# Kernel tuning notes

Measured on AMD Instinct MI355X. Metric: run time of the kernel, lower is better.

Reference implementation:

```python
import math
import jax
import jax.numpy as jnp
from jax import lax
import numpy as np

D_MODEL = 1024
BATCH = 16
SEQ = 2048
DEPTH = 2
DEC_BATCH = 2
DEC_SEQ = 16384

BRANCH_W = 512
N_BRANCH = 3
HY_W = BRANCH_W
HY_ORDER = 2
HY_SHORT = 3
HY_EMB = 33
HY_FILTER_HIDDEN = 64
HY_FAST_PCT = 0.3
HY_SLOW_PCT = 1.5
HY_TARGET = 1e-2
MLA_HEADS = 4
MLA_NOPE = 128
MLA_ROPE = 64
MLA_V = 128
MLA_Q_LORA = 256
MLA_KV_LORA = 128
ROPE_THETA = 10000.0
Q_BLOCK = 128
GDN_HEADS = 4
GDN_DK = 128
GDN_DV = 128
GDN_CONV = 3
GDN_CHUNK = 64
D_FF = -(-8 * D_MODEL // (3 * 256)) * 256
NORM_EPS = 1e-6

IN_SIZES = (
    (HY_ORDER + 1) * HY_W,
    MLA_Q_LORA,
    MLA_KV_LORA + MLA_ROPE,
    GDN_HEADS * (2 * GDN_DK + GDN_DV),
    GDN_HEADS * GDN_DV,
    2 * GDN_HEADS,
    2 * GDN_HEADS,
    N_BRANCH * D_MODEL,
)
D_IN = sum(IN_SIZES)


def rms_norm(x, g):
    xf = x.astype(jnp.float32)
    y = xf * lax.rsqrt(jnp.mean(xf * xf, axis=-1, keepdims=True) + NORM_EPS)
    return (y * g.astype(jnp.float32)).astype(x.dtype)


def centred_dwconv(x, w):
    k = w.shape[0]
    p = k // 2
    L = x.shape[1]
    xp = jnp.pad(x, ((0, 0), (p, p), (0, 0)))
    out = xp[:, 0:L] * w[0]
    for i in range(1, k):
        out = out + xp[:, i:i + L] * w[i]
    return out


def hyena_filter_bank(L, w1, b1, freq, w2, b2, w3):
    f32 = jnp.float32
    t = jnp.linspace(0.0, 1.0, L, dtype=f32)[:, None]
    bands = (HY_EMB - 1) // 2
    wpos = (2.0 * math.pi / L) * jnp.arange(L, dtype=f32)[:, None]
    fr = jnp.linspace(1e-4, bands - 1, bands, dtype=f32)[None, :]
    feats = jnp.concatenate([t, jnp.cos(fr * wpos), -jnp.sin(fr * wpos)], axis=-1)
    freq = freq.astype(f32)
    h = jnp.sin(freq * (feats @ w1.astype(f32) + b1.astype(f32)))
    h = jnp.sin(freq * (h @ w2.astype(f32) + b2.astype(f32)))
    h = (h @ w3.astype(f32)).reshape(L, HY_ORDER, 2, HY_W)
    deltas = jnp.abs(jnp.linspace(math.log(HY_TARGET) / HY_SLOW_PCT,
                                  math.log(HY_TARGET) / HY_FAST_PCT, HY_W, dtype=f32))
    h = h * jnp.exp(-t * deltas)[:, None, None, :]
    fwd = h[:, :, 0]
    bwd = h[1:, :, 1][::-1]
    kern = jnp.concatenate([fwd, jnp.zeros((1, HY_ORDER, HY_W), f32), bwd], axis=0)
    kern = kern / jnp.sum(jnp.abs(kern), axis=0, keepdims=True)
    return jnp.fft.rfft(kern, axis=0)


def hyena_mixer(u, conv_w, conv_b, w1, b1, freq, w2, b2, w3, skip):
    L = u.shape[1]
    u = (centred_dwconv(u, conv_w) + conv_b).astype(jnp.float32)
    x1, x2, v = jnp.split(u, 3, axis=-1)
    kf = hyena_filter_bank(L, w1, b1, freq, w2, b2, w3)
    z = v
    for o, gate in enumerate((x1, x2)):
        zf = jnp.fft.rfft(z, n=2 * L, axis=1)
        conv = jnp.fft.irfft(zf * kf[None, :, o], n=2 * L, axis=1)[:, :L]
        z = gate * (conv + skip[o].astype(jnp.float32) * z)
    return z


def rope_tables(L):
    half = MLA_ROPE // 2
    inv = ROPE_THETA ** (-jnp.arange(half, dtype=jnp.float32) / half)
    ang = jnp.arange(L, dtype=jnp.float32)[:, None] * inv[None, :]
    return jnp.cos(ang), jnp.sin(ang)


def apply_rope(x, cos, sin):
    x1, x2 = jnp.split(x, 2, axis=-1)
    return jnp.concatenate([x1 * cos - x2 * sin, x2 * cos + x1 * sin], axis=-1).astype(x.dtype)


def mla_mixer(q_lat, kv_lat, q_norm, wq_b, kv_norm, wkv_b):
    B, L, _ = q_lat.shape
    q = (rms_norm(q_lat, q_norm) @ wq_b).reshape(B, L, MLA_HEADS, MLA_NOPE + MLA_ROPE)
    q_nope, q_pe = q[..., :MLA_NOPE], q[..., MLA_NOPE:]
    c_kv, k_pe = kv_lat[..., :MLA_KV_LORA], kv_lat[..., MLA_KV_LORA:]
    kv = (rms_norm(c_kv, kv_norm) @ wkv_b).reshape(B, L, MLA_HEADS, MLA_NOPE + MLA_V)
    k_nope, v = kv[..., :MLA_NOPE], kv[..., MLA_NOPE:]
    cos, sin = rope_tables(L)
    q_pe = apply_rope(q_pe, cos[:, None, :], sin[:, None, :])
    k_pe = apply_rope(k_pe, cos, sin)
    scale = (MLA_NOPE + MLA_ROPE) ** -0.5
    nblk = L // Q_BLOCK
    qn_b = jnp.moveaxis(q_nope.reshape(B, nblk, Q_BLOCK, MLA_HEADS, MLA_NOPE), 1, 0)
    qp_b = jnp.moveaxis(q_pe.reshape(B, nblk, Q_BLOCK, MLA_HEADS, MLA_ROPE), 1, 0)

    def attend(args):
        qn, qp = args
        s = (jnp.einsum('bqhd,bkhd->bhqk', qn, k_nope)
             + jnp.einsum('bqhr,bkr->bhqk', qp, k_pe))
        p = jax.nn.softmax(s.astype(jnp.float32) * scale, axis=-1).astype(v.dtype)
        return jnp.einsum('bhqk,bkhd->bqhd', p, v)

    o = lax.map(attend, (qn_b, qp_b))
    return jnp.moveaxis(o, 0, 1).reshape(B, L, MLA_HEADS * MLA_V)


def l2_normalise(x):
    return x * lax.rsqrt(jnp.sum(x * x, axis=-1, keepdims=True) + NORM_EPS)


def chunk_gated_delta(q, k, v, g, beta):
    B, L, H, DK = q.shape
    DV = v.shape[-1]
    C = GDN_CHUNK
    N = L // C

    def chunks(t):
        return jnp.swapaxes(t.reshape(B, N, C, H, t.shape[-1]), 2, 3)

    q, k, v = chunks(q), chunks(k), chunks(v)
    g = jnp.swapaxes(g.reshape(B, N, C, H), 2, 3)
    beta = jnp.swapaxes(beta.reshape(B, N, C, H), 2, 3)
    gc = jnp.cumsum(g, axis=-1)
    idx = jnp.arange(C)
    causal = idx[:, None] >= idx[None, :]
    strict = idx[:, None] > idx[None, :]
    decay_mask = jnp.exp(jnp.where(causal, gc[..., :, None] - gc[..., None, :], -jnp.inf))
    kb = k * beta[..., None]
    vb = v * beta[..., None]
    a_strict = jnp.where(strict, jnp.einsum('bnhid,bnhjd->bnhij', kb, k) * decay_mask, 0.0)
    m = a_strict + jnp.eye(C, dtype=q.dtype)
    rhs = jnp.concatenate([vb, kb * jnp.exp(gc)[..., None]], axis=-1)
    sol = lax.linalg.triangular_solve(m, rhs, left_side=True, lower=True, unit_diagonal=True)
    u, w = sol[..., :DV], sol[..., DV:]
    attn_qk = jnp.einsum('bnhid,bnhjd->bnhij', q, k) * decay_mask
    q_dec = q * jnp.exp(gc)[..., None]
    k_dec = k * jnp.exp(gc[..., -1:] - gc)[..., None]
    chunk_decay = jnp.exp(gc[..., -1])

    def step(S, xs):
        w_c, u_c, qd, kd, aqk, dec = xs
        v_new = u_c - jnp.einsum('bhcd,bhde->bhce', w_c, S)
        o = jnp.einsum('bhcd,bhde->bhce', qd, S) + jnp.einsum('bhij,bhje->bhie', aqk, v_new)
        S = S * dec[..., None, None] + jnp.einsum('bhcd,bhce->bhde', kd, v_new)
        return S, o

    xs = tuple(jnp.moveaxis(t, 1, 0) for t in (w, u, q_dec, k_dec, attn_qk, chunk_decay))
    S0 = jnp.zeros((B, H, DK, DV), q.dtype)
    _, o = lax.scan(step, S0, xs)
    return jnp.transpose(o, (1, 0, 3, 2, 4)).reshape(B, L, H, DV)


def gdn_mixer(qkv, z, b_raw, a_raw, conv_w, a_log, dt_bias, out_norm):
    B, L, _ = qkv.shape
    f32 = jnp.float32
    qkv = jax.nn.silu(centred_dwconv(qkv, conv_w).astype(f32))
    nqk = GDN_HEADS * GDN_DK
    q = l2_normalise(qkv[..., :nqk].reshape(B, L, GDN_HEADS, GDN_DK)) * (GDN_DK ** -0.5)
    k = l2_normalise(qkv[..., nqk:2 * nqk].reshape(B, L, GDN_HEADS, GDN_DK))
    v = qkv[..., 2 * nqk:].reshape(B, L, GDN_HEADS, GDN_DV)
    beta = jax.nn.sigmoid(b_raw.astype(f32)).reshape(B, L, 2, GDN_HEADS)
    g = (-jnp.exp(a_log.astype(f32))
         * jax.nn.softplus(a_raw.astype(f32).reshape(B, L, 2, GDN_HEADS) + dt_bias.astype(f32)))
    o_f = chunk_gated_delta(q, k, v, g[:, :, 0], beta[:, :, 0])
    flip = lambda t: jnp.flip(t, axis=1)
    o_b = flip(chunk_gated_delta(flip(q), flip(k), flip(v), flip(g[:, :, 1]), flip(beta[:, :, 1])))
    o = rms_norm(o_f + o_b, out_norm) * jax.nn.silu(z.astype(f32).reshape(B, L, GDN_HEADS, GDN_DV))
    return o.reshape(B, L, GDN_HEADS * GDN_DV)


def trunk_layer(x, norm_mix_pre, norm_mix_post, norm_ffn_pre, norm_ffn_post, w_in,
                hy_conv_w, hy_conv_b, hy_ffn_w1, hy_ffn_b1, hy_sin_freq, hy_ffn_w2, hy_ffn_b2,
                hy_ffn_w3, hy_skip, mla_q_norm, mla_wq_b, mla_kv_norm, mla_wkv_b,
                gdn_conv_w, gdn_a_log, gdn_dt_bias, gdn_out_norm,
                w_branch, w_out, w_gate, w_up, w_down):
    B, L, _ = x.shape
    dt = x.dtype
    h = rms_norm(x, norm_mix_pre)
    proj = h @ w_in
    points = [int(p) for p in np.cumsum(IN_SIZES)[:-1]]
    hy_in, mla_q, mla_kv, gdn_qkv, gdn_z, gdn_b, gdn_a, gate_logits = jnp.split(proj, points, axis=-1)
    o_hy = hyena_mixer(hy_in, hy_conv_w, hy_conv_b, hy_ffn_w1, hy_ffn_b1, hy_sin_freq,
                       hy_ffn_w2, hy_ffn_b2, hy_ffn_w3, hy_skip)
    o_mla = mla_mixer(mla_q, mla_kv, mla_q_norm, mla_wq_b, mla_kv_norm, mla_wkv_b)
    o_gdn = gdn_mixer(gdn_qkv, gdn_z, gdn_b, gdn_a, gdn_conv_w, gdn_a_log, gdn_dt_bias, gdn_out_norm)
    gates = jax.nn.sigmoid(gate_logits.astype(jnp.float32)).astype(dt).reshape(B, L, N_BRANCH, D_MODEL)
    branches = (o_hy, o_mla, o_gdn)
    merged = gates[:, :, 0] * (branches[0].astype(dt) @ w_branch[0])
    for i in range(1, N_BRANCH):
        merged = merged + gates[:, :, i] * (branches[i].astype(dt) @ w_branch[i])
    x = x + rms_norm(merged @ w_out, norm_mix_post)
    h = rms_norm(x, norm_ffn_pre)
    f = (jax.nn.silu(h @ w_gate) * (h @ w_up)) @ w_down
    return x + rms_norm(f, norm_ffn_post)


def setup_inputs(seed: int = 0) -> dict:
    key = jax.random.key(seed)
    ks = iter(jax.random.split(key, 40))
    f32 = jnp.float32

    def nrm(shape, scale):
        return scale * jax.random.normal(next(ks), shape, f32)

    def gain(shape):
        return 1.0 + 0.05 * jax.random.normal(next(ks), shape, f32)

    D = D_MODEL
    x_prompt = nrm((BATCH, SEQ, D), 1.0)
    x_sample = nrm((DEC_BATCH, DEC_SEQ, D), 1.0)
    a_log = jnp.log(jax.random.uniform(next(ks), (DEPTH, 2, GDN_HEADS), f32, 1.0, 16.0))
    dt0 = jnp.exp(jax.random.uniform(next(ks), (DEPTH, 2, GDN_HEADS), f32,
                                     math.log(1e-3), math.log(1e-1)))
    dt_bias = dt0 + jnp.log(-jnp.expm1(-dt0))
    return {
        "x_prompt": x_prompt,
        "x_sample": x_sample,
        "norm_mix_pre": gain((DEPTH, D)),
        "norm_mix_post": gain((DEPTH, D)),
        "norm_ffn_pre": gain((DEPTH, D)),
        "norm_ffn_post": gain((DEPTH, D)),
# ... rest of the reference not shown
```

## Files before the change

### kernel.hip

```cpp
#include <hip/hip_runtime.h>
#include <hip/hip_cooperative_groups.h>
#include <cstdio>
#include <cmath>
namespace cg = cooperative_groups;

typedef unsigned short bf16;
using bf16x8 = __attribute__((ext_vector_type(8))) short;
using f32x4 = __attribute__((ext_vector_type(4))) float;
#define DI __device__ __forceinline__
#define NTHR 512
#define MFMA16(a, b, c) __builtin_amdgcn_mfma_f32_16x16x32_bf16((a), (b), (c), 0, 0, 0)

constexpr int DM = 1024;
constexpr int T = 32768;
constexpr int DFF = 2816;
constexpr int DIN = 7120;
constexpr float EPS = 1e-6f;

constexpr size_t E_WIN = 4224ull * 1024, E_WGT = 3072ull * 1024, E_WQ = 768ull * 256, E_WKV = 1024ull * 128,
                 E_WBR = 3ull * 1024 * 512, E_WOUT = 1024ull * 1024, E_WGU = 5632ull * 1024, E_WDN = 1024ull * 2816;
constexpr size_t EO_WIN = 0, EO_WGT = EO_WIN + E_WIN, EO_WQ = EO_WGT + E_WGT, EO_WKV = EO_WQ + E_WQ, EO_WBR = EO_WKV + E_WKV,
                 EO_WOUT = EO_WBR + E_WBR, EO_WGU = EO_WOUT + E_WOUT, EO_WDN = EO_WGU + E_WGU, E_WL = EO_WDN + E_WDN;
constexpr size_t OFF_W = 0;
constexpr size_t SZ_WL = E_WL * 2;
// ... 293 lines not shown
      for (int i = 0; i < MI; ++i) a[i] = *(const bf16x8*)(sp + (aoff[i] ^ (kk << 5)));
#pragma unroll
      for (int j = 0; j < NJ; ++j) b[j] = *(const bf16x8*)(sp + (boff[j] ^ (kk << 5)));
#pragma unroll
      for (int i = 0; i < MI; ++i)
#pragma unroll
        for (int j = 0; j < NJ; ++j) acc[i][j] = MFMA16(a[i], b[j], acc[i][j]);
    }
    st = (st == 2) ? 0 : st + 1;
  }
#undef G3_ISSUE
}
#define ACC2_FOREACH(WM_, MI_, NJ_, BODY)                                                  \
  {                                                                                        \
    const int lane_ = otid() & 63, wave_ = otid() >> 6;                                    \
    const int wm_ = wave_ / (8 / WM_), wn_ = wave_ % (8 / WM_);                            \
    _Pragma("unroll") for (int i = 0; i < MI_; ++i) _Pragma("unroll") for (int j = 0; j < NJ_; ++j) \
    _Pragma("unroll") for (int r = 0; r < 4; ++r) {                                        \
      const int row = wm_ * 16 * MI_ + i * 16 + (lane_ >> 4) * 4 + r;                      \
      const int col = wn_ * 16 * NJ_ + j * 16 + (lane_ & 15);                              \
      BODY                                                                                 \
    }                                                                                      \
  }
template <typename AT>
DI void compute_rstd2(const AT* A, int lda, int Kn, float* rstd, int rows) {
  const int tid = otid();
  const int tpr = NTHR / rows;
  const int row = tid / tpr, part = tid % tpr;
  const AT* p = A + (size_t)row * lda + part * (Kn / tpr);
  float s = 0.f;
  for (int k = 0; k < Kn / tpr; ++k) { const float v = ld_f(p + k); s += v * v; }
  s += __shfl_xor(s, 1); if (tpr == 4) s += __shfl_xor(s, 2);
  __syncthreads();
  if (part == 0) rstd[row] = rsqrtf(s / (float)Kn + EPS);
  __syncthreads();
}

#define ACC_FOREACH(BODY)                                                                  \
  {                                                                                        \
    const int lane_ = otid() & 63, wave_ = otid() >> 6;                          \
    const int wm_ = wave_ >> 2, wn_ = wave_ & 3;                                           \
    _Pragma("unroll") for (int i = 0; i < 4; ++i) _Pragma("unroll") for (int j = 0; j < 2; ++j) \
    _Pragma("unroll") for (int r = 0; r < 4; ++r) {                                        \
      const int row = wm_ * 64 + i * 16 + (lane_ >> 4) * 4 + r;                            \
      const int col = wn_ * 32 + j * 16 + (lane_ & 15);                                    \
      BODY                                                                                 \
// ... 4 lines not shown
  bf16* XB = (bf16*)(c.ws + OFF_XB);
  for (size_t i = ((size_t)blockIdx.x * NTHR + otid()) * 8; i < (size_t)T * DM; i += (size_t)gridDim.x * NTHR * 8) {
    const f32x4 a = *(const f32x4*)(c.xin + i), b = *(const f32x4*)(c.xin + i + 4);
    *(u32x4*)(XB + i) = cvt8(a, b);
  }
}
DI void phase_inproj(const Ctx& c) {
  bf16* lds = (bf16*)c.smem; float* rstd = (float*)(c.smem + GEMM3_LDS);
  const bf16* Wt = (const bf16*)(c.ws + OFF_W + c.layer * SZ_WL) + EO_WIN;
  const bf16* XB = (const bf16*)(c.ws + OFF_XB);
  int last_mt = -1;
  for (int tile = blockIdx.x; tile < 128 * 33; tile += gridDim.x) {
    const int mt = tile & 127, nt = tile >> 7;
    if (mt != last_mt) { compute_rstd2<float>(c.xin + (size_t)mt * 256 * DM, DM, DM, rstd, 256); last_mt = mt; }
    f32x4 acc[4][4]; acc2_zero<4, 4>(acc);
    gemm2<4, 4, 4, bf16>(acc, XB + (size_t)mt * 256 * DM, DM, Wt + (size_t)nt * 128 * DM, DM, DM, lds);
    bf16* dst; int ldd, c0;
    if (nt < 12) { dst = (bf16*)(c.ws + OFF_PHY); ldd = 1536; c0 = nt * 128; }
    else if (nt < 14) { dst = (bf16*)(c.ws + OFF_PMQ); ldd = 256; c0 = (nt - 12) * 128; }
    else if (nt < 16) { dst = (bf16*)(c.ws + OFF_PMKV); ldd = 256; c0 = (nt - 14) * 128; }
    else if (nt < 28) { dst = (bf16*)(c.ws + OFF_PGQKV); ldd = 1536; c0 = (nt - 16) * 128; }
    else if (nt < 32) { dst = (bf16*)(c.ws + OFF_PGZ); ldd = 512; c0 = (nt - 28) * 128; }
    else { dst = (bf16*)(c.ws + OFF_PGBA); ldd = 128; c0 = 0; }
    ACC2_FOREACH(4, 4, 4, dst[(size_t)(mt * 256 + row) * ldd + c0 + col] = f2bf(acc[i][j][r] * rstd[row]);)
  }
}

DI void phase_hyconv(const Ctx& c) {
  bf16* tileT = (bf16*)c.smem;
  const bf16* P = (const bf16*)(c.ws + OFF_PHY);
  const float* cw = c.in[7] + (size_t)c.layer * 3 * 1536;
  const float* cb = c.in[8] + (size_t)c.layer * 1536;
  const int tid = otid();
  const int L = c.L;
  for (int it = blockIdx.x; it < (T / 64) * 24; it += gridDim.x) {
    const int tt = it % (T / 64), ct = it / (T / 64);
    const int t0 = tt * 64, c0 = ct * 64;
    {
      const int tr = tid >> 3, cs = (tid & 7) * 8;
      const int tok = t0 + tr, n = tok & (L - 1);
      float cur[8], prv[8], nxt[8];
      unpack8(*(const uint4*)(P + (size_t)tok * 1536 + c0 + cs), cur);
      if (n > 0) unpack8(*(const uint4*)(P + (size_t)(tok - 1) * 1536 + c0 + cs), prv);
      else { for (int e = 0; e < 8; ++e) prv[e] = 0.f; }
      if (n < L - 1) unpack8(*(const uint4*)(P + (size_t)(tok + 1) * 1536 + c0 + cs), nxt);
      else { for (int e = 0; e < 8; ++e) nxt[e] = 0.f; }
#pragma unroll
// ... 9 lines not shown
      const int cg_ = c0 + ch, part = cg_ >> 9, cc = cg_ & 511;
      const int seq = t0 >> c.logL, n0 = t0 & (L - 1);
      bf16* dst = (bf16*)(c.ws + OFF_X1 + (size_t)part * SZ_T512) + ((size_t)(seq * 512 + cc)) * L + n0 + ts;
      *(uint4*)dst = *(const uint4*)(tileT + ch * 72 + ts);
    }
    __syncthreads();
  }
}

DI void phase_mla_proj(const Ctx& c) {
  bf16* lds = (bf16*)c.smem; float* rstd = (float*)(c.smem + GEMM3_LDS);
  const bf16* W = (const bf16*)(c.ws + OFF_W + c.layer * SZ_WL);
  const bf16* Pq = (const bf16*)(c.ws + OFF_PMQ);
  const bf16* Pkv = (const bf16*)(c.ws + OFF_PMKV);
  bf16* Q = (bf16*)(c.ws + OFF_Q); bf16* Kb = (bf16*)(c.ws + OFF_K); bf16* Vt = (bf16*)(c.ws + OFF_VT);
  const int L = c.L;
  int last_mt = -1;
  for (int tile = blockIdx.x; tile < 256 * 6; tile += gridDim.x) {
    const int mt = tile & 255, nt = tile >> 8;
    const bf16* A = Pq + (size_t)mt * 128 * 256;
    if (mt != last_mt) { compute_rstd2<bf16>(A, 256, 256, rstd, 128); last_mt = mt; }
    f32x4 acc[2][4]; acc2_zero<2, 4>(acc);
    gemm2<4, 2, 4, bf16>(acc, A, 256, W + EO_WQ + (size_t)nt * 128 * 256, 256, 256, lds);
    ACC2_FOREACH(4, 2, 4, Q[(size_t)(mt * 128 + row) * 768 + nt * 128 + col] = f2bf(acc[i][j][r] * rstd[row]);)
  }
  last_mt = -1;
  for (int tile = blockIdx.x; tile < 256 * 8; tile += gridDim.x) {
    const int mt = tile & 255, nt = tile >> 8;
    const bf16* A = Pkv + (size_t)mt * 128 * 256;
    if (mt != last_mt) { compute_rstd2<bf16>(A, 256, 128, rstd, 128); last_mt = mt; }
    f32x4 acc[2][4]; acc2_zero<2, 4>(acc);
    gemm2<4, 2, 4, bf16>(acc, A, 256, W + EO_WKV + (size_t)nt * 128 * 128, 128, 128, lds);
    const int h = nt >> 1;
    if ((nt & 1) == 0) {
      ACC2_FOREACH(4, 2, 4, Kb[(size_t)(mt * 128 + row) * 768 + h * 192 + col] = f2bf(acc[i][j][r] * rstd[row]);)
    } else {
      const int lane = otid() & 63, wave = otid() >> 6, wm = wave >> 1, wn = wave & 1;
#pragma unroll
      for (int i = 0; i < 2; ++i)
#pragma unroll
        for (int j = 0; j < 4; ++j) {
          const int row0 = wm * 32 + i * 16 + (lane >> 4) * 4;
          const int col = wn * 64 + j * 16 + (lane & 15);
          const int tok = mt * 128 + row0;
          const int seq = tok >> c.logL, n = tok & (L - 1);
          uint2 v;
          v.x = pack2(acc[i][j][0] * rstd[row0], acc[i][j][1] * rstd[row0 + 1]);
          v.y = pack2(acc[i][j][2] * rstd[row0 + 2], acc[i][j][3] * rstd[row0 + 3]);
          *(uint2*)(Vt + ((size_t)((seq * 4 + h) * 128 + col)) * L + n) = v;
        }
    }
  }
}

DI void phase_gdn_prep(const Ctx& c) {
  const bf16* P = (const bf16*)(c.ws + OFF_PGQKV);
  const bf16* Pba = (const bf16*)(c.ws + OFF_PGBA);
  const float* cw = c.in[20] + (size_t)c.layer * 3 * 1536;
// ... 119 lines not shown
#pragma unroll
      for (int j = 0; j < 4; ++j)
#pragma unroll
        for (int r = 0; r < 4; ++r) {
          const int i = hw * 16 + (lane >> 4) * 4 + r, jj = j * 16 + (lane & 15);
          const float dec = (i >= jj) ? __expf(gcs[i] - gcs[jj]) : 0.f;
          Am[i * 68 + jj] = (i > jj) ? bs[i] * kk[j][r] * dec : 0.f;
          CAQK[(size_t)item * 4096 + i * 64 + jj] = f2bf((i >= jj) ? qk[j][r] * dec : 0.f);
        }
    }
    __syncthreads();
    {
      float sol[64];
      const bf16* src = (ht < 128) ? GV : GK;
      const int cc = ht & 127;
#pragma unroll
      for (int i = 0; i < 64; ++i) {
        float v = bf2f(src[(size_t)(tokb + pos(i)) * 512 + h * 128 + cc]) * bs[i];
        if (ht >= 128) v *= __expf(gcs[i]);
        sol[i] = v;
      }
#pragma unroll
      for (int i = 1; i < 64; ++i) {
        float s = sol[i];
#pragma unroll
        for (int m = 0; m < i; ++m) s -= Am[i * 68 + m] * sol[m];
        sol[i] = s;
      }
      bf16* dst = ((ht < 128) ? CU : CW) + (size_t)item * 8192 + cc;
#pragma unroll
      for (int i = 0; i < 64; ++i) dst[i * 128] = f2bf(sol[i]);
    }
    if (ht < 64) GC[(size_t)item * 64 + ht] = gcs[ht];
    __syncthreads();
  }
}

DI void gdn_scan_item(const Ctx& c, int item) {
  const int tid = otid(), lane = tid & 63, w = tid >> 6;
  const int dvs = item & 3, dir = (item >> 2) & 1, h = (item >> 3) & 3, seq = item >> 5;
  const int L = c.L, NC = L / 64, tokb = seq * L;
  bf16* Wl = (bf16*)c.smem;
  bf16* Ql = Wl + 64 * 136;
  bf16* Ktl = Ql + 64 * 136;
  bf16* AQl = Ktl + 128 * 72;
  bf16* St = AQl + 64 * 72;
  bf16* VNt = St + 32 * 136;
  bf16* VNs = VNt + 32 * 72;
  float* gcs = (float*)(VNs + 32 * 72);
  const bf16* GQ = (const bf16*)(c.ws + OFF_GQ); const bf16* GK = (const bf16*)(c.ws + OFF_GK);
// ... 190 lines not shown
      for (int d = 0; d < 8; ++d) {
        const bf16* vrow = vs_ + (d * 16 + fr) * 72 + q4;
        const u32x2 lo = *(const u32x2*)(vrow + (2 * kk) * 16), hi = *(const u32x2*)(vrow + (2 * kk + 1) * 16);
        u32x4 av; av[0] = lo[0]; av[1] = lo[1]; av[2] = hi[0]; av[3] = hi[1];
        oacc[d] = MFMA16(__builtin_bit_cast(bf16x8, av), pbv, oacc[d]);
      }
    }
    if (kt + 1 < ntile) ATT_STORE((kt + 1) & 1)
    if (kt + 2 < ntile) ATT_LOAD(kt + 2)
    __syncthreads();
  }
#undef ATT_LOAD
#undef ATT_STORE
  float l = l_;
  l += __shfl_xor(l, 16); l += __shfl_xor(l, 32);
  const float inv = 1.f / l;
#pragma unroll
  for (int d = 0; d < 8; ++d) {
    u32x2 o; o[0] = pack2(oacc[d][0] * inv, oacc[d][1] * inv); o[1] = pack2(oacc[d][2] * inv, oacc[d][3] * inv);
    *(u32x2*)(Og + (size_t)(tq0 + fr) * 512 + h * 128 + d * 16 + q4) = o;
  }
}

DI float2 cmul(float2 a, float2 b) { return make_float2(a.x * b.x - a.y * b.y, a.x * b.y + a.y * b.x); }
DI float2 cmulc(float2 a, float2 b) { return make_float2(a.x * b.x + a.y * b.y, a.y * b.x - a.x * b.y); }
template <bool INV>
DI void fft_lds(float2* buf, int L, int logL, int gtid, int NTG) {
  if (!INV) {
    int s = L >> 1;
    if (logL & 1) {
      const float is2 = 0.5f / (float)s;
      for (int t = gtid; t < (L >> 1); t += NTG) {
        const int k = t & (s - 1), i = ((t - k) << 1) | k, j = i + s;
        const float2 a = buf[i], b = buf[j];
        const float fr = (float)k * is2;
        const float2 w = make_float2(cos2pi(fr), sin2pi(fr));
        buf[i] = make_float2(a.x + b.x, a.y + b.y);
        buf[j] = cmulc(make_float2(a.x - b.x, a.y - b.y), w);
      }
      __syncthreads();
      s >>= 1;
    }
    for (; s >= 2; s >>= 2) {
      const int S = s >> 1;
      const float i4 = 0.25f / (float)S;
      for (int t = gtid; t < (L >> 2); t += NTG) {
        const int k = t & (S - 1), base = ((t - k) << 2) | k;
        const float2 a0 = buf[base], a1 = buf[base + S], a2 = buf[base + 2 * S], a3 = buf[base + 3 * S];
        const float fr = (float)k * i4;
        const float2 w1 = make_float2(cos2pi(fr), sin2pi(fr));
        const float2 w2 = make_float2(w1.x * w1.x - w1.y * w1.y, 2.f * w1.x * w1.y);
        const float2 x0 = make_float2(a0.x + a2.x, a0.y + a2.y);
        const float2 x2 = cmulc(make_float2(a0.x - a2.x, a0.y - a2.y), w1);
        const float2 x1 = make_float2(a1.x + a3.x, a1.y + a3.y);
        const float2 d13 = cmulc(make_float2(a1.x - a3.x, a1.y - a3.y), w1);
        const float2 x3 = make_float2(d13.y, -d13.x);
        buf[base] = make_float2(x0.x + x1.x, x0.y + x1.y);
        buf[base + S] = cmulc(make_float2(x0.x - x1.x, x0.y - x1.y), w2);
        buf[base + 2 * S] = make_float2(x2.x + x3.x, x2.y + x3.y);
        buf[base + 3 * S] = cmulc(make_float2(x2.x - x3.x, x2.y - x3.y), w2);
      }
      __syncthreads();
    }
  } else {
    int S = 1;
    const int nf = logL >> 1;
    for (int f = 0; f < nf; ++f, S <<= 2) {
      const float i4 = 0.25f / (float)S;
      for (int t = gtid; t < (L >> 2); t += NTG) {
        const int k = t & (S - 1), base = ((t - k) << 2) | k;
        const float2 p0 = buf[base], p1 = buf[base + S], p2 = buf[base + 2 * S], p3 = buf[base + 3 * S];
        const float fr = (float)k * i4;
        const float2 w1 = make_float2(cos2pi(fr), sin2pi(fr));
        const float2 w2 = make_float2(w1.x * w1.x - w1.y * w1.y, 2.f * w1.x * w1.y);
        const float2 b1 = cmul(p1, w2), b3 = cmul(p3, w2);
        const float2 q0 = make_float2(p0.x + b1.x, p0.y + b1.y), q1 = make_float2(p0.x - b1.x, p0.y - b1.y);
        const float2 q2 = make_float2(p2.x + b3.x, p2.y + b3.y), q3 = make_float2(p2.x - b3.x, p2.y - b3.y);
        const float2 c2 = cmul(q2, w1);
        const float2 t3 = cmul(q3, w1); const float2 c3 = make_float2(-t3.y, t3.x);
        buf[base] = make_float2(q0.x + c2.x, q0.y + c2.y);
        buf[base + 2 * S] = make_float2(q0.x - c2.x, q0.y - c2.y);
        buf[base + S] = make_float2(q1.x + c3.x, q1.y + c3.y);
        buf[base + 3 * S] = make_float2(q1.x - c3.x, q1.y - c3.y);
      }
      __syncthreads();
    }
    if (logL & 1) {
      const int s = L >> 1;
      const float is2 = 0.5f / (float)s;
      for (int t = gtid; t < (L >> 1); t += NTG) {
        const int k = t & (s - 1), i = ((t - k) << 1) | k, j = i + s;
        const float2 a = buf[i];
        const float fr = (float)k * is2;
        const float2 b = cmul(buf[j], make_float2(cos2pi(fr), sin2pi(fr)));
        buf[i] = make_float2(a.x + b.x, a.y + b.y);
        buf[j] = make_float2(a.x - b.x, a.y - b.y);
      }
      __syncthreads();
    }
  }
}

DI void hyena_item(const Ctx& c, int ch, float* red) {
  const int tid = otid(), lane = tid & 63, w = tid >> 6;
  const int L = c.L, logL = c.logL;
  const int G = (L == 2048) ? 4 : 1;
  const int NTG = NTHR / G, grp = tid / NTG, gtid = tid - grp * NTG;
  float2* buf0 = (float2*)c.smem;
  float2* bufg = buf0 + (size_t)grp * L;
  float* w3s = (float*)(c.smem + (size_t)G * L * 8);
  float2* HFB = (float2*)(c.ws + OFF_HYSCR + (size_t)blockIdx.x * SZ_HYSCR_BLK);
  float2* SPEC = HFB + 16384;
  float2* PART = HFB + 3 * 16384 + (size_t)grp * L;
  const bf16* H2t = (const bf16*)(c.ws + OFF_H2 + c.layer * SZ_H2L) + (c.group ? 64 * 2048 : 0);
  const float* w3 = c.in[14] + (size_t)c.layer * 64 * 2048;
  const float delta = fabsf(-3.0701134573253943f + (float)ch * ((-15.350567286626972f + 3.0701134573253943f) / 511.0f));
  const float tden = 1.0f / (float)(L - 1);
  const float i2L = 0.5f / (float)L;
  const int npairs = c.nseq >> 1;
// ... 6 lines not shown
      float hf0 = 0.f, hb0 = 0.f, hf1 = 0.f, hb1 = 0.f;
#pragma unroll 16
      for (int j = 0; j < 64; ++j) {
        const unsigned hv = *(const unsigned*)(H2t + (size_t)j * L + n2);
        const float h0 = lo16(hv), h1 = hi16(hv), wf = w3s[j], wb = w3s[64 + j];
        hf0 += h0 * wf; hb0 += h0 * wb; hf1 += h1 * wf; hb1 += h1 * wb;
      }
      const float d0 = __expf(-((float)n2 * tden) * delta), d1 = __expf(-((float)(n2 + 1) * tden) * delta);
      hf0 *= d0; hb0 *= d0; hf1 *= d1; hb1 *= d1;
      buf0[n2] = make_float2(hf0, hb0); buf0[n2 + 1] = make_float2(hf1, hb1);
      asum += fabsf(hf0) + (n2 > 0 ? fabsf(hb0) : 0.f) + fabsf(hf1) + fabsf(hb1);
    }
#pragma unroll
    for (int m = 32; m >= 1; m >>= 1) asum += __shfl_xor(asum, m);
    if (lane == 0) red[w] = asum;
    __syncthreads();
    float tot = 0.f;
#pragma unroll
    for (int i = 0; i < 8; ++i) tot += red[i];
    const float inv = 1.f / tot;
    for (int n = tid; n < L; n += NTHR) { const float2 v = buf0[n]; HFB[n] = make_float2(v.x * inv, v.y * inv); }
    __syncthreads();
    for (int p = 0; p < 2; ++p) {
      for (int n = tid; n < L; n += NTHR) {
        const float hfn = HFB[n].x;
        const float hbm = (n > 0) ? HFB[L - n].y : 0.f;
        if (p == 0) buf0[n] = make_float2(hfn + hbm, 0.f);
        else {
          const float v = hfn - hbm; const float fr = (float)n * i2L;
          buf0[n] = make_float2(v * cos2pi(fr), -v * sin2pi(fr));
        }
      }
      __syncthreads();
      fft_lds<false>(buf0, L, logL, tid, NTHR);
      for (int n = tid; n < L; n += NTHR) SPEC[p * 16384 + n] = buf0[n];
      __syncthreads();
    }
    const float skip = c.in[15][(size_t)c.layer * 1024 + o * 512 + ch];
    const float scale = 0.5f / (float)L;
    const bf16* zin = (const bf16*)(c.ws + (o == 0 ? OFF_V : OFF_Z1));
    const bf16* gate = (const bf16*)(c.ws + (o == 0 ? OFF_X1 : OFF_X2));
    bf16* zo = (bf16*)(c.ws + (o == 0 ? OFF_Z1 : OFF_ZOUT));
    for (int pr0 = 0; pr0 < npairs; pr0 += G) {
      const int pr = pr0 + grp;
      const size_t r0 = ((size_t)(2 * pr) * 512 + ch) * L, r1 = ((size_t)(2 * pr + 1) * 512 + ch) * L;
      for (int p = 0; p < 2; ++p) {
        for (int n = gtid; n < L; n += NTG) {
          const float a = bf2f(zin[r0 + n]), b = bf2f(zin[r1 + n]);
          if (p == 0) bufg[n] = make_float2(a, b);
          else {
            const float fr = (float)n * i2L; const float cs = cos2pi(fr), sn = sin2pi(fr);
            bufg[n] = make_float2(a * cs + b * sn, b * cs - a * sn);
          }
        }
        __syncthreads();
        fft_lds<false>(bufg, L, logL, gtid, NTG);
        for (int n = gtid; n < L; n += NTG) bufg[n] = cmul(bufg[n], SPEC[p * 16384 + n]);
        __syncthreads();
        fft_lds<true>(bufg, L, logL, gtid, NTG);
        if (p == 0) {
          for (int n = gtid; n < L; n += NTG) PART[n] = bufg[n];
        } else {
          for (int n = gtid; n < L; n += NTG) {
            const float2 y = bufg[n], pt = PART[n];
            const float fr = (float)n * i2L; const float cs = cos2pi(fr), sn = sin2pi(fr);
            const float cx = (pt.x + (y.x * cs - y.y * sn)) * scale;
            const float cy = (pt.y + (y.x * sn + y.y * cs)) * scale;
            const float z0 = bf2f(zin[r0 + n]), z1 = bf2f(zin[r1 + n]);
            const float g0 = bf2f(gate[r0 + n]), g1 = bf2f(gate[r1 + n]);
            zo[r0 + n] = f2bf(g0 * (cx + skip * z0));
            zo[r1 + n] = f2bf(g1 * (cy + skip * z1));
          }
        }
        __syncthreads();
      }
    }
  }
}

DI void phase_post_mix(const Ctx& c) {
  const int tid = otid(), lane = tid & 63, wave = tid >> 6;
  const bf16* OFp = (const bf16*)(c.ws + OFF_OF); const bf16* OBp = (const bf16*)(c.ws + OFF_OB);
  const bf16* Z = (const bf16*)(c.ws + OFF_PGZ);
  const float* on = c.in[23] + c.layer * 128;
  bf16* Og = (bf16*)(c.ws + OFF_OGDN);
  for (int tok = blockIdx.x * 8 + wave; tok < T; tok += gridDim.x * 8) {
// ... 32 lines not shown
    }
    __syncthreads();
  }
}

DI void gemm_rownorm_residual(const Ctx& c, int m0, const bf16* A, int lda, int K, const bf16* Wt, const float* gpost,
                              const float* xres, float* xdst, bf16* xbdst, bf16* lds, float* rowss, float* rstd_next) {
  bf16* YS = (bf16*)(c.ws + OFF_YS);
  const int tid = otid();
  rowss[tid] = 0.f;
  __syncthreads();
  for (int nt = 0; nt < 4; ++nt) {
    f32x4 acc[4][4]; acc2_zero<4, 4>(acc);
    gemm2<2, 4, 4, bf16>(acc, A, lda, Wt + (size_t)nt * 256 * K, K, K, lds);
    const int lane = tid & 63, wave = tid >> 6, wm = wave >> 2, wn = wave & 3;
#pragma unroll
    for (int i = 0; i < 4; ++i)
#pragma unroll
      for (int r = 0; r < 4; ++r) {
        const int row = wm * 64 + i * 16 + (lane >> 4) * 4 + r;
        float ss = (acc[i][0][r] * acc[i][0][r] + acc[i][1][r] * acc[i][1][r]) + (acc[i][2][r] * acc[i][2][r] + acc[i][3][r] * acc[i][3][r]);
        ss += __shfl_xor(ss, 1); ss += __shfl_xor(ss, 2); ss += __shfl_xor(ss, 4); ss += __shfl_xor(ss, 8);
        if ((lane & 15) == 0) rowss[wn * 128 + row] += ss;
#pragma unroll
        for (int j = 0; j < 4; ++j)
          YS[(size_t)(m0 + row) * 1024 + nt * 256 + wn * 64 + j * 16 + (lane & 15)] = f2bf(acc[i][j][r]);
      }
  }
  __syncthreads();
  {
    const int row = tid >> 2, part = tid & 3;
    const float rs = rsqrtf(((rowss[row] + rowss[128 + row]) + (rowss[256 + row] + rowss[384 + row])) * (1.0f / 1024.0f) + EPS);
    float ss2 = 0.f;
    for (int cc = part * 256; cc < part * 256 + 256; cc += 8) {
      float y[8];
      unpack8(*(const uint4*)(YS + (size_t)(m0 + row) * 1024 + cc), y);
      const f32x4 x0 = *(const f32x4*)(xres + (size_t)(m0 + row) * DM + cc), x1 = *(const f32x4*)(xres + (size_t)(m0 + row) * DM + cc + 4);
      const f32x4 g0 = *(const f32x4*)(gpost + cc), g1 = *(const f32x4*)(gpost + cc + 4);
      f32x4 o0, o1;
#pragma unroll
      for (int e = 0; e < 4; ++e) { o0[e] = x0[e] + y[e] * rs * g0[e]; o1[e] = x1[e] + y[4 + e] * rs * g1[e]; ss2 += o0[e] * o0[e] + o1[e] * o1[e]; }
      *(f32x4*)(xdst + (size_t)(m0 + row) * DM + cc) = o0; *(f32x4*)(xdst + (size_t)(m0 + row) * DM + cc + 4) = o1;
      *(u32x4*)(xbdst + (size_t)(m0 + row) * DM + cc) = cvt8(o0, o1);
    }
    ss2 += __shfl_xor(ss2, 1); ss2 += __shfl_xor(ss2, 2);
    if (part == 0) rstd_next[row] = rsqrtf(ss2 * (1.0f / 1024.0f) + EPS);
  }
  __syncthreads();
}

DI void phase_tail(const Ctx& c) {
  bf16* lds = (bf16*)c.smem;
  float* rstd = (float*)(c.smem + GEMM3_LDS); float* rowss = rstd + 128; float* rstd2 = rowss + 512;
  const bf16* W = (const bf16*)(c.ws + OFF_W + c.layer * SZ_WL);
  bf16* MERGED = (bf16*)(c.ws + OFF_MERGED);
  bf16* F = (bf16*)(c.ws + OFF_F);
  bf16* XB = (bf16*)(c.ws + OFF_XB);
  const int tid = otid(), lane = tid & 63, wave = tid >> 6, wm = wave >> 2, wn = wave & 3;
  for (int mt = blockIdx.x; mt < 256; mt += gridDim.x) {
    const int m0 = mt * 128;
    compute_rstd2<float>(c.xin + (size_t)m0 * DM, DM, DM, rstd, 128);
    for (int nt = 0; nt < 8; ++nt) {
      const int wm2 = wave >> 1;
      f32x4 am[2][4]; acc2_zero<2, 4>(am);
#pragma unroll 1
      for (int b = 0; b < 3; ++b) {
        unsigned gp[2][4][2];
        {
          f32x4 ag[2][4]; acc2_zero<2, 4>(ag);
          gemm2<4, 2, 4, bf16>(ag, XB + (size_t)m0 * DM, DM, W + EO_WGT + ((size_t)b * 1024 + nt * 128) * DM, DM, DM, lds);
#pragma unroll
          for (int i = 0; i < 2; ++i)
#pragma unroll
            for (int j = 0; j < 4; ++j) {
              const int row0 = wm2 * 32 + i * 16 + (lane >> 4) * 4;
              gp[i][j][0] = pack2(sigmoidf_(ag[i][j][0] * rstd[row0]), sigmoidf_(ag[i][j][1] * rstd[row0 + 1]));
              gp[i][j][1] = pack2(sigmoidf_(ag[i][j][2] * rstd[row0 + 2]), sigmoidf_(ag[i][j][3] * rstd[row0 + 3]));
            }
        }
        f32x4 ab[2][4]; acc2_zero<2, 4>(ab);
        const bf16* Ob = (const bf16*)(c.ws + OFF_OHY + (size_t)b * SZ_T512) + (size_t)m0 * 512;
        gemm2<4, 2, 4, bf16>(ab, Ob, 512, W + EO_WBR + ((size_t)b * 1024 + nt * 128) * 512, 512, 512, lds);
#pragma unroll
        for (int i = 0; i < 2; ++i)
#pragma unroll
          for (int j = 0; j < 4; ++j) {
            am[i][j][0] += lo16(gp[i][j][0]) * ab[i][j][0]; am[i][j][1] += hi16(gp[i][j][0]) * ab[i][j][1];
            am[i][j][2] += lo16(gp[i][j][1]) * ab[i][j][2]; am[i][j][3] += hi16(gp[i][j][1]) * ab[i][j][3];
          }
      }
      ACC2_FOREACH(4, 2, 4, MERGED[(size_t)(m0 + row) * 1024 + nt * 128 + col] = f2bf(am[i][j][r]);)
    }
    __syncthreads();
    gemm_rownorm_residual(c, m0, MERGED + (size_t)m0 * 1024, 1024, 1024, W + EO_WOUT, c.in[3] + c.layer * DM,
                          c.xin, c.xout, MERGED, lds, rowss, rstd2);
    for (int nt = 0; nt < 22; ++nt) {
      f32x4 acc[4][4]; acc2_zero<4, 4>(acc);
      gemm2<2, 4, 4, bf16>(acc, MERGED + (size_t)m0 * 1024, 1024, W + EO_WGU + (size_t)nt * 256 * DM, DM, DM, lds);
#pragma unroll
      for (int i = 0; i < 4; ++i)
#pragma unroll
        for (int r = 0; r < 4; ++r) {
          const int row = wm * 64 + i * 16 + (lane >> 4) * 4 + r;
          const float rs = rstd2[row];
#pragma unroll
          for (int pp = 0; pp < 2; ++pp) {
            const float g = acc[i][2 * pp][r] * rs, u = acc[i][2 * pp + 1][r] * rs;
            F[(size_t)(m0 + row) * DFF + (nt * 8 + wn * 2 + pp) * 16 + (lane & 15)] = f2bf(siluf_(g) * u);
          }
        }
    }
    __syncthreads();
    gemm_rownorm_residual(c, m0, F + (size_t)m0 * DFF, DFF, DFF, W + EO_WDN, c.in[5] + c.layer * DM,
                          c.xout, c.xout, XB, lds, rowss, rstd);
  }
}

DI void grid_barrier(unsigned* bar, unsigned nb, unsigned& target) {
  asm volatile("s_waitcnt vmcnt(0) lgkmcnt(0)" ::: "memory");
  __syncthreads();
  target += nb;
  if (otid() == 0) {
    __builtin_amdgcn_fence(__ATOMIC_RELEASE, "agent");
    asm volatile("s_waitcnt vmcnt(0)" ::: "memory");
    __hip_atomic_fetch_add(bar, 1u, __ATOMIC_RELAXED, __HIP_MEMORY_SCOPE_AGENT);
    while (__hip_atomic_load(bar, __ATOMIC_RELAXED, __HIP_MEMORY_SCOPE_AGENT) < target) __builtin_amdgcn_s_sleep(2);
    __builtin_amdgcn_fence(__ATOMIC_ACQUIRE, "agent");
    asm volatile("s_waitcnt vmcnt(0)" ::: "memory");
  }
  __syncthreads();
}
#define GRID_SYNC() grid_barrier(bar, gridDim.x, bar_target)
extern "C" __global__ void __launch_bounds__(NTHR) mega(Params p) {
// ... 38 lines not shown
      phase_gdn_prep(c);
      GRID_SYNC();
      phase_rope(c);
      phase_gdn_c1(c);
      GRID_SYNC();
      {
        const int n_scan = c.nseq * 32, n_hy = 512, n_att = c.nseq * 4 * (c.L / 128);
        const int total = n_scan + n_hy + n_att;
        int* my = ctr + (group * 2 + layer);
        for (;;) {
          __syncthreads();
          if (otid() == 0) s_item = atomicAdd(my, 1);
          __syncthreads();
          const int it = s_item;
          if (it >= total) break;
          if (it < n_scan) gdn_scan_item(c, it);
          else {
            const int i2 = it - n_scan, g3 = i2 / 3, r3 = i2 - g3 * 3;
            if (r3 < 2) attn_item(c, g3 * 2 + r3); else hyena_item(c, g3, s_red);
          }
        }
      }
      GRID_SYNC();
      phase_post_mix(c);
      GRID_SYNC();
      phase_tail(c);
      GRID_SYNC();
    }
  }
}

extern "C" void kernel_launch(void* const* d_in, const int* in_sizes, int n_in,
                              void* d_out, int out_size, void* d_ws, size_t ws_size,
                              hipStream_t stream) {
  static int grid_blocks = 0;
  if (!grid_blocks) {
    int dev = 0, cus = 0, per_cu = 0;
    (void)hipGetDevice(&dev);
    (void)hipDeviceGetAttribute(&cus, hipDeviceAttributeMultiprocessorCount, dev);
    (void)hipFuncSetAttribute((const void*)mega, hipFuncAttributeMaxDynamicSharedMemorySize, (int)DYN_LDS);
    (void)hipOccupancyMaxActiveBlocksPerMultiprocessor(&per_cu, mega, NTHR, DYN_LDS);
    if (per_cu < 1) per_cu = 1;
    grid_blocks = cus * per_cu;
    if (grid_blocks > 256) grid_blocks = 256;
  }
  if (ws_size < WS_NEED) fprintf(stderr, "workspace too small: %zu < %zu\n", ws_size, (size_t)WS_NEED);
  (void)hipMemsetAsync((char*)d_ws + OFF_SMALL, 0, 4096, stream);
  Params p{};
// ... 7 lines not shown
```

Before: 21.32 ms.

## Stage GEMM epilogues through LDS, fuse post-mix into tail, vectorize FFT

GEMM epilogues in the input projection, MLA projections, merge, SwiGLU and out-projection now write bf16 results into an LDS tile and flush them as coalesced 16-byte rows, replacing scattered 2-byte global stores. The post-mix phase (GDN output norm and gating, Hyena output transpose) moves into a per-row-tile helper called at the start of the tail phase, which removes one grid barrier. The FFT butterflies use two-wide float vectors with unrolled loops, and the triangular solve splits its dot product across four accumulators to shorten the dependency chain. Costs are extra __syncthreads and LDS traffic per tile, plus possible register pressure from the unrolling.

```diff
diff --git a/kernel.hip b/kernel.hip
--- a/kernel.hip
+++ b/kernel.hip
@@ -339,6 +339,16 @@
       BODY                                                                                 \
     }                                                                                      \
   }
+template <int BN_OUT> DI void ct_put(bf16* lds, int row, int col, float v) { lds[row * (BN_OUT + 8) + col] = f2bf(v); }
+template <int BM, int BN_OUT>
+DI void ct_flush(bf16* lds, bf16* dst, int ldd) {
+  __syncthreads();
+  constexpr int CH = BN_OUT / 8;
+  for (int id = otid(); id < BM * CH; id += NTHR) {
+    const int row = id / CH, ch = id - row * CH;
+    *(u32x4*)(dst + (size_t)row * ldd + ch * 8) = *(const u32x4*)(lds + row * (BN_OUT + 8) + ch * 8);
+  }
+}
 template <typename AT>
 DI void compute_rstd2(const AT* A, int lda, int Kn, float* rstd, int rows) {
   const int tid = otid();
@@ -389,7 +399,9 @@
     else if (nt < 28) { dst = (bf16*)(c.ws + OFF_PGQKV); ldd = 1536; c0 = (nt - 16) * 128; }
     else if (nt < 32) { dst = (bf16*)(c.ws + OFF_PGZ); ldd = 512; c0 = (nt - 28) * 128; }
     else { dst = (bf16*)(c.ws + OFF_PGBA); ldd = 128; c0 = 0; }
-    ACC2_FOREACH(4, 4, 4, dst[(size_t)(mt * 256 + row) * ldd + c0 + col] = f2bf(acc[i][j][r] * rstd[row]);)
+    __syncthreads();
+    ACC2_FOREACH(4, 4, 4, ct_put<128>(lds, row, col, acc[i][j][r] * rstd[row]);)
+    ct_flush<256, 128>(lds, dst + (size_t)(mt * 256) * ldd + c0, ldd);
   }
 }
 
@@ -445,7 +457,9 @@
     if (mt != last_mt) { compute_rstd2<bf16>(A, 256, 256, rstd, 128); last_mt = mt; }
     f32x4 acc[2][4]; acc2_zero<2, 4>(acc);
     gemm2<4, 2, 4, bf16>(acc, A, 256, W + EO_WQ + (size_t)nt * 128 * 256, 256, 256, lds);
-    ACC2_FOREACH(4, 2, 4, Q[(size_t)(mt * 128 + row) * 768 + nt * 128 + col] = f2bf(acc[i][j][r] * rstd[row]);)
+    __syncthreads();
+    ACC2_FOREACH(4, 2, 4, ct_put<128>(lds, row, col, acc[i][j][r] * rstd[row]);)
+    ct_flush<128, 128>(lds, Q + (size_t)(mt * 128) * 768 + nt * 128, 768);
   }
   last_mt = -1;
   for (int tile = blockIdx.x; tile < 256 * 8; tile += gridDim.x) {
@@ -456,7 +470,9 @@
     gemm2<4, 2, 4, bf16>(acc, A, 256, W + EO_WKV + (size_t)nt * 128 * 128, 128, 128, lds);
     const int h = nt >> 1;
     if ((nt & 1) == 0) {
-      ACC2_FOREACH(4, 2, 4, Kb[(size_t)(mt * 128 + row) * 768 + h * 192 + col] = f2bf(acc[i][j][r] * rstd[row]);)
+      __syncthreads();
+      ACC2_FOREACH(4, 2, 4, ct_put<128>(lds, row, col, acc[i][j][r] * rstd[row]);)
+      ct_flush<128, 128>(lds, Kb + (size_t)(mt * 128) * 768 + h * 192, 768);
     } else {
       const int lane = otid() & 63, wave = otid() >> 6, wm = wave >> 1, wn = wave & 1;
 #pragma unroll
@@ -622,10 +638,13 @@
       }
 #pragma unroll
       for (int i = 1; i < 64; ++i) {
-        float s = sol[i];
-#pragma unroll
-        for (int m = 0; m < i; ++m) s -= Am[i * 68 + m] * sol[m];
-        sol[i] = s;
+        float s0 = sol[i], s1 = 0.f, s2 = 0.f, s3 = 0.f;
+#pragma unroll
+        for (int m = 0; m < i; ++m) {
+          const float t_ = Am[i * 68 + m] * sol[m];
+          if ((m & 3) == 0) s0 -= t_; else if ((m & 3) == 1) s1 -= t_; else if ((m & 3) == 2) s2 -= t_; else s3 -= t_;
+        }
+        sol[i] = (s0 + s1) + (s2 + s3);
       }
       bf16* dst = ((ht < 128) ? CU : CW) + (size_t)item * 8192 + cc;
 #pragma unroll
@@ -862,21 +881,25 @@
   }
 }
 
+typedef float v2f __attribute__((ext_vector_type(2)));
+DI v2f vcmul(v2f a, v2f b) { return a.xx * b + a.yy * v2f{-b.y, b.x}; }
+DI v2f vcmulc(v2f a, v2f b) { return a.xx * v2f{b.x, -b.y} + a.yy * v2f{b.y, b.x}; }
 DI float2 cmul(float2 a, float2 b) { return make_float2(a.x * b.x - a.y * b.y, a.x * b.y + a.y * b.x); }
-DI float2 cmulc(float2 a, float2 b) { return make_float2(a.x * b.x + a.y * b.y, a.y * b.x - a.x * b.y); }
 template <bool INV>
-DI void fft_lds(float2* buf, int L, int logL, int gtid, int NTG) {
+DI void fft_lds(float2* buf_, int L, int logL, int gtid, int NTG) {
+  v2f* buf = (v2f*)buf_;
   if (!INV) {
     int s = L >> 1;
     if (logL & 1) {
       const float is2 = 0.5f / (float)s;
+#pragma unroll 4
       for (int t = gtid; t < (L >> 1); t += NTG) {
         const int k = t & (s - 1), i = ((t - k) << 1) | k, j = i + s;
-        const float2 a = buf[i], b = buf[j];
+        const v2f a = buf[i], b = buf[j];
         const float fr = (float)k * is2;
-        const float2 w = make_float2(cos2pi(fr), sin2pi(fr));
-        buf[i] = make_float2(a.x + b.x, a.y + b.y);
-        buf[j] = cmulc(make_float2(a.x - b.x, a.y - b.y), w);
+        const v2f w = v2f{cos2pi(fr), sin2pi(fr)};
+        buf[i] = a + b;
+        buf[j] = vcmulc(a - b, w);
       }
       __syncthreads();
       s >>= 1;
@@ -884,21 +907,22 @@
     for (; s >= 2; s >>= 2) {
       const int S = s >> 1;
       const float i4 = 0.25f / (float)S;
+#pragma unroll 4
       for (int t = gtid; t < (L >> 2); t += NTG) {
         const int k = t & (S - 1), base = ((t - k) << 2) | k;
-        const float2 a0 = buf[base], a1 = buf[base + S], a2 = buf[base + 2 * S], a3 = buf[base + 3 * S];
+        const v2f a0 = buf[base], a1 = buf[base + S], a2 = buf[base + 2 * S], a3 = buf[base + 3 * S];
         const float fr = (float)k * i4;
-        const float2 w1 = make_float2(cos2pi(fr), sin2pi(fr));
-        const float2 w2 = make_float2(w1.x * w1.x - w1.y * w1.y, 2.f * w1.x * w1.y);
-        const float2 x0 = make_float2(a0.x + a2.x, a0.y + a2.y);
-        const float2 x2 = cmulc(make_float2(a0.x - a2.x, a0.y - a2.y), w1);
-        const float2 x1 = make_float2(a1.x + a3.x, a1.y + a3.y);
-        const float2 d13 = cmulc(make_float2(a1.x - a3.x, a1.y - a3.y), w1);
-        const float2 x3 = make_float2(d13.y, -d13.x);
-        buf[base] = make_float2(x0.x + x1.x, x0.y + x1.y);
-        buf[base + S] = cmulc(make_float2(x0.x - x1.x, x0.y - x1.y), w2);
-        buf[base + 2 * S] = make_float2(x2.x + x3.x, x2.y + x3.y);
-        buf[base + 3 * S] = cmulc(make_float2(x2.x - x3.x, x2.y - x3.y), w2);
+        const v2f w1 = v2f{cos2pi(fr), sin2pi(fr)};
+        const v2f w2 = vcmul(w1, w1);
+        const v2f x0 = a0 + a2;
+        const v2f x2 = vcmulc(a0 - a2, w1);
+        const v2f x1 = a1 + a3;
+        const v2f d13 = vcmulc(a1 - a3, w1);
+        const v2f x3 = v2f{d13.y, -d13.x};
+        buf[base] = x0 + x1;
+        buf[base + S] = vcmulc(x0 - x1, w2);
+        buf[base + 2 * S] = x2 + x3;
+        buf[base + 3 * S] = vcmulc(x2 - x3, w2);
       }
       __syncthreads();
     }
@@ -907,34 +931,35 @@
     const int nf = logL >> 1;
     for (int f = 0; f < nf; ++f, S <<= 2) {
       const float i4 = 0.25f / (float)S;
+#pragma unroll 4
       for (int t = gtid; t < (L >> 2); t += NTG) {
         const int k = t & (S - 1), base = ((t - k) << 2) | k;
-        const float2 p0 = buf[base], p1 = buf[base + S], p2 = buf[base + 2 * S], p3 = buf[base + 3 * S];
+        const v2f p0 = buf[base], p1 = buf[base + S], p2 = buf[base + 2 * S], p3 = buf[base + 3 * S];
         const float fr = (float)k * i4;
-        const float2 w1 = make_float2(cos2pi(fr), sin2pi(fr));
-        const float2 w2 = make_float2(w1.x * w1.x - w1.y * w1.y, 2.f * w1.x * w1.y);
-        const float2 b1 = cmul(p1, w2), b3 = cmul(p3, w2);
-        const float2 q0 = make_float2(p0.x + b1.x, p0.y + b1.y), q1 = make_float2(p0.x - b1.x, p0.y - b1.y);
-        const float2 q2 = make_float2(p2.x + b3.x, p2.y + b3.y), q3 = make_float2(p2.x - b3.x, p2.y - b3.y);
-        const float2 c2 = cmul(q2, w1);
-        const float2 t3 = cmul(q3, w1); const float2 c3 = make_float2(-t3.y, t3.x);
-        buf[base] = make_float2(q0.x + c2.x, q0.y + c2.y);
-        buf[base + 2 * S] = make_float2(q0.x - c2.x, q0.y - c2.y);
-        buf[base + S] = make_float2(q1.x + c3.x, q1.y + c3.y);
-        buf[base + 3 * S] = make_float2(q1.x - c3.x, q1.y - c3.y);
+        const v2f w1 = v2f{cos2pi(fr), sin2pi(fr)};
+        const v2f w2 = vcmul(w1, w1);
+        const v2f b1 = vcmul(p1, w2), b3 = vcmul(p3, w2);
+        const v2f q0 = p0 + b1, q1 = p0 - b1, q2 = p2 + b3, q3 = p2 - b3;
+        const v2f c2 = vcmul(q2, w1);
+        const v2f t3 = vcmul(q3, w1); const v2f c3 = v2f{-t3.y, t3.x};
+        buf[base] = q0 + c2;
+        buf[base + 2 * S] = q0 - c2;
+        buf[base + S] = q1 + c3;
+        buf[base + 3 * S] = q1 - c3;
       }
       __syncthreads();
     }
     if (logL & 1) {
       const int s = L >> 1;
       const float is2 = 0.5f / (float)s;
+#pragma unroll 4
       for (int t = gtid; t < (L >> 1); t += NTG) {
         const int k = t & (s - 1), i = ((t - k) << 1) | k, j = i + s;
-        const float2 a = buf[i];
+        const v2f a = buf[i];
         const float fr = (float)k * is2;
-        const float2 b = cmul(buf[j], make_float2(cos2pi(fr), sin2pi(fr)));
-        buf[i] = make_float2(a.x + b.x, a.y + b.y);
-        buf[j] = make_float2(a.x - b.x, a.y - b.y);
+        const v2f b = vcmul(buf[j], v2f{cos2pi(fr), sin2pi(fr)});
+        buf[i] = a + b;
+        buf[j] = a - b;
       }
       __syncthreads();
     }
@@ -987,6 +1012,7 @@
     for (int n = tid; n < L; n += NTHR) { const float2 v = buf0[n]; HFB[n] = make_float2(v.x * inv, v.y * inv); }
     __syncthreads();
     for (int p = 0; p < 2; ++p) {
+#pragma unroll 4
       for (int n = tid; n < L; n += NTHR) {
         const float hfn = HFB[n].x;
         const float hbm = (n > 0) ? HFB[L - n].y : 0.f;
@@ -1010,6 +1036,7 @@
       const int pr = pr0 + grp;
       const size_t r0 = ((size_t)(2 * pr) * 512 + ch) * L, r1 = ((size_t)(2 * pr + 1) * 512 + ch) * L;
       for (int p = 0; p < 2; ++p) {
+#pragma unroll 4
         for (int n = gtid; n < L; n += NTG) {
           const float a = bf2f(zin[r0 + n]), b = bf2f(zin[r1 + n]);
           if (p == 0) bufg[n] = make_float2(a, b);
@@ -1020,13 +1047,16 @@
         }
         __syncthreads();
         fft_lds<false>(bufg, L, logL, gtid, NTG);
+#pragma unroll 4
         for (int n = gtid; n < L; n += NTG) bufg[n] = cmul(bufg[n], SPEC[p * 16384 + n]);
         __syncthreads();
         fft_lds<true>(bufg, L, logL, gtid, NTG);
         if (p == 0) {
+#pragma unroll 4
           for (int n = gtid; n < L; n += NTG) PART[n] = bufg[n];
         } else {
-          for (int n = gtid; n < L; n += NTG) {
+  #pragma unroll 4
+        for (int n = gtid; n < L; n += NTG) {
             const float2 y = bufg[n], pt = PART[n];
             const float fr = (float)n * i2L; const float cs = cos2pi(fr), sn = sin2pi(fr);
             const float cx = (pt.x + (y.x * cs - y.y * sn)) * scale;
@@ -1105,10 +1135,10 @@
         float ss = (acc[i][0][r] * acc[i][0][r] + acc[i][1][r] * acc[i][1][r]) + (acc[i][2][r] * acc[i][2][r] + acc[i][3][r] * acc[i][3][r]);
         ss += __shfl_xor(ss, 1); ss += __shfl_xor(ss, 2); ss += __shfl_xor(ss, 4); ss += __shfl_xor(ss, 8);
         if ((lane & 15) == 0) rowss[wn * 128 + row] += ss;
-#pragma unroll
-        for (int j = 0; j < 4; ++j)
-          YS[(size_t)(m0 + row) * 1024 + nt * 256 + wn * 64 + j * 16 + (lane & 15)] = f2bf(acc[i][j][r]);
-      }
+      }
+    __syncthreads();
+    ACC2_FOREACH(2, 4, 4, ct_put<256>(lds, row, col, acc[i][j][r]);)
+    ct_flush<128, 256>(lds, YS + (size_t)m0 * 1024 + nt * 256, 1024);
   }
   __syncthreads();
   {
@@ -1132,6 +1162,51 @@
   __syncthreads();
 }
 
+DI void post_mix_rows(const Ctx& c, int m0) {
+  const int tid = otid(), lane = tid & 63, wave = tid >> 6;
+  const bf16* OFp = (const bf16*)(c.ws + OFF_OF); const bf16* OBp = (const bf16*)(c.ws + OFF_OB);
+  const bf16* Z = (const bf16*)(c.ws + OFF_PGZ);
+  const float* on = c.in[23] + c.layer * 128;
+  bf16* Og = (bf16*)(c.ws + OFF_OGDN);
+  for (int tk = wave; tk < 128; tk += 8) {
+    const int tok = m0 + tk;
+    float a[8], b[8], z[8], v[8];
+    unpack8(*(const uint4*)(OFp + (size_t)tok * 512 + lane * 8), a);
+    unpack8(*(const uint4*)(OBp + (size_t)tok * 512 + lane * 8), b);
+    unpack8(*(const uint4*)(Z + (size_t)tok * 512 + lane * 8), z);
+    float ss = 0.f;
+#pragma unroll
+    for (int e = 0; e < 8; ++e) { a[e] += b[e]; ss += a[e] * a[e]; }
+    ss += __shfl_xor(ss, 1); ss += __shfl_xor(ss, 2); ss += __shfl_xor(ss, 4); ss += __shfl_xor(ss, 8);
+    const float rs = rsqrtf(ss * (1.0f / 128.0f) + EPS);
+#pragma unroll
+    for (int e = 0; e < 8; ++e) v[e] = a[e] * rs * on[(lane & 15) * 8 + e] * siluf_(z[e]);
+    *(uint4*)(Og + (size_t)tok * 512 + lane * 8) = pack8(v);
+  }
+  bf16* tile = (bf16*)c.smem;
+  const bf16* ZO = (const bf16*)(c.ws + OFF_ZOUT);
+  bf16* Oh = (bf16*)(c.ws + OFF_OHY);
+  const int L = c.L;
+  __syncthreads();
+  for (int it = 0; it < 16; ++it) {
+    const int t0 = m0 + (it & 1) * 64, c0 = (it >> 1) * 64, seq = t0 >> c.logL, n0 = t0 & (L - 1);
+    {
+      const int ch = tid >> 3, ts = (tid & 7) * 8;
+      *(uint4*)(tile + ch * 72 + ts) = *(const uint4*)(ZO + ((size_t)(seq * 512 + c0 + ch)) * L + n0 + ts);
+    }
+    __syncthreads();
+    {
+      const int tr = tid >> 3, cs = (tid & 7) * 8;
+      unsigned short v[8];
+#pragma unroll
+      for (int e = 0; e < 8; ++e) v[e] = tile[(cs + e) * 72 + tr];
+      uint4 o; o.x = v[0] | ((unsigned)v[1] << 16); o.y = v[2] | ((unsigned)v[3] << 16); o.z = v[4] | ((unsigned)v[5] << 16); o.w = v[6] | ((unsigned)v[7] << 16);
+      *(uint4*)(Oh + (size_t)(t0 + tr) * 512 + c0 + cs) = o;
+    }
+    __syncthreads();
+  }
+}
+
 DI void phase_tail(const Ctx& c) {
   bf16* lds = (bf16*)c.smem;
   float* rstd = (float*)(c.smem + GEMM3_LDS); float* rowss = rstd + 128; float* rstd2 = rowss + 512;
@@ -1142,6 +1217,7 @@
   const int tid = otid(), lane = tid & 63, wave = tid >> 6, wm = wave >> 2, wn = wave & 3;
   for (int mt = blockIdx.x; mt < 256; mt += gridDim.x) {
     const int m0 = mt * 128;
+    post_mix_rows(c, m0);
     compute_rstd2<float>(c.xin + (size_t)m0 * DM, DM, DM, rstd, 128);
     for (int nt = 0; nt < 8; ++nt) {
       const int wm2 = wave >> 1;
@@ -1172,7 +1248,9 @@
             am[i][j][2] += lo16(gp[i][j][1]) * ab[i][j][2]; am[i][j][3] += hi16(gp[i][j][1]) * ab[i][j][3];
           }
       }
-      ACC2_FOREACH(4, 2, 4, MERGED[(size_t)(m0 + row) * 1024 + nt * 128 + col] = f2bf(am[i][j][r]);)
+      __syncthreads();
+      ACC2_FOREACH(4, 2, 4, ct_put<128>(lds, row, col, am[i][j][r]);)
+      ct_flush<128, 128>(lds, MERGED + (size_t)m0 * 1024 + nt * 128, 1024);
     }
     __syncthreads();
     gemm_rownorm_residual(c, m0, MERGED + (size_t)m0 * 1024, 1024, 1024, W + EO_WOUT, c.in[3] + c.layer * DM,
@@ -1180,6 +1258,7 @@
     for (int nt = 0; nt < 22; ++nt) {
       f32x4 acc[4][4]; acc2_zero<4, 4>(acc);
       gemm2<2, 4, 4, bf16>(acc, MERGED + (size_t)m0 * 1024, 1024, W + EO_WGU + (size_t)nt * 256 * DM, DM, DM, lds);
+      __syncthreads();
 #pragma unroll
       for (int i = 0; i < 4; ++i)
 #pragma unroll
@@ -1189,9 +1268,10 @@
 #pragma unroll
           for (int pp = 0; pp < 2; ++pp) {
             const float g = acc[i][2 * pp][r] * rs, u = acc[i][2 * pp + 1][r] * rs;
-            F[(size_t)(m0 + row) * DFF + (nt * 8 + wn * 2 + pp) * 16 + (lane & 15)] = f2bf(siluf_(g) * u);
+            ct_put<128>(lds, row, (wn * 2 + pp) * 16 + (lane & 15), siluf_(g) * u);
           }
         }
+      ct_flush<128, 128>(lds, F + (size_t)m0 * DFF + nt * 128, DFF);
     }
     __syncthreads();
     gemm_rownorm_residual(c, m0, F + (size_t)m0 * DFF, DFF, DFF, W + EO_WDN, c.in[5] + c.layer * DM,
@@ -1276,8 +1356,6 @@
         }
       }
       GRID_SYNC();
-      phase_post_mix(c);
-      GRID_SYNC();
       phase_tail(c);
       GRID_SYNC();
     }
```

After: 21.13 ms. No clear change (-0.9%).
